# Kernel optimization log

Measured on AMD Instinct MI355X. Metric: run time of the kernel, lower is better.

## Reference

```python
"""Two-layer interleaved hybrid decoder trunk (causal).

Layer 0: macaron half-step SwiGLU -> Griffin recurrent block (RG-LRU) -> macaron half-step SwiGLU.
Layer 1: macaron half-step SwiGLU -> LongNet-style mixture of dilated sliding-window attentions
         (QK-norm, shared T5 relative-position bias, groups merged by softmax denominators) -> half-step SwiGLU.
Input  x: (BATCH, SEQ, D_MODEL) float32.  Output: (BATCH, SEQ, D_MODEL).
"""
import math
import jax, jax.numpy as jnp
from jax import lax

D_MODEL = 1024
BATCH = 8
SEQ = 2048
DEPTH = 2

N_MIXERS = 2
N_A_LAYERS = (DEPTH + 1) // 2
N_B_LAYERS = DEPTH // 2
RMS_EPS = 1e-6

D_FF = 2816
FFN_RES = 0.5

D_RNN = 1280
N_RNN_BLOCKS = 10
RNN_BLOCK = D_RNN // N_RNN_BLOCKS
CONV_WIDTH = 4
LRU_C = 8.0

HEAD_DIM = 64
HEADS_PER_GROUP = D_MODEL // HEAD_DIM
DILATION_GROUPS = ((128, 1), (512, 4), (2048, 16))
N_GROUPS = len(DILATION_GROUPS)
N_ATT_HEADS = N_GROUPS * HEADS_PER_GROUP
QKV_WIDTH = 3 * N_ATT_HEADS * HEAD_DIM
ATT_OUT_WIDTH = HEADS_PER_GROUP * HEAD_DIM
N_BUCKETS = 32
MAX_DISTANCE = 2048


def rms_norm(x, g):
    xf = x.astype(jnp.float32)
    y = xf * lax.rsqrt(jnp.mean(xf * xf, axis=-1, keepdims=True) + RMS_EPS)
    return (y * g.astype(jnp.float32)).astype(x.dtype)


def swiglu(x, w_in, w_out):
    gate, up = jnp.split(x @ w_in, 2, axis=-1)
    return (jax.nn.silu(gate) * up) @ w_out


def rglru_mixer(x, w_in, conv_w, conv_b, w_a, b_a, w_x, b_x, lam, w_out):
    B, S, _ = x.shape
    gate, u = jnp.split(x @ w_in, 2, axis=-1)
    up = jnp.pad(u, ((0, 0), (CONV_WIDTH - 1, 0), (0, 0)))
    conv = conv_b
    for k in range(CONV_WIDTH):
        conv = conv + up[:, k:k + S] * conv_w[k]
    uf = conv.astype(jnp.float32)
    ub = uf.reshape(B, S, N_RNN_BLOCKS, RNN_BLOCK)
    r = jax.nn.sigmoid(jnp.einsum('bsnc,ncd->bsnd', ub, w_a.astype(jnp.float32)).reshape(B, S, D_RNN) + b_a.astype(jnp.float32))
    i = jax.nn.sigmoid(jnp.einsum('bsnc,ncd->bsnd', ub, w_x.astype(jnp.float32)).reshape(B, S, D_RNN) + b_x.astype(jnp.float32))
    log_a = -LRU_C * r * jax.nn.softplus(-lam.astype(jnp.float32))
    a = jnp.exp(log_a)
    b = jnp.sqrt(-jnp.expm1(2.0 * log_a)) * (i * uf)

    def combine(left, right):
        a1, b1 = left
        a2, b2 = right
        return a1 * a2, a2 * b1 + b2

    _, h = lax.associative_scan(combine, (a, b), axis=1)
    y = h.astype(x.dtype) * jax.nn.gelu(gate)
    return y @ w_out


def t5_causal_bucket(dist):
    max_exact = N_BUCKETS // 2
    n = jnp.maximum(dist, 0)
    nf = jnp.maximum(n, 1).astype(jnp.float32)
    large = max_exact + (jnp.log(nf / max_exact) / math.log(MAX_DISTANCE / max_exact) * (N_BUCKETS - max_exact)).astype(jnp.int32)
    large = jnp.minimum(large, N_BUCKETS - 1)
    return jnp.where(n < max_exact, n, large)


def dilated_group(q, k, v, bias_tbl, window, dilation):
    B, S, H, Dh = q.shape
    d = dilation
    blk = window // dilation
    span = d * blk
    Sp = ((S + span - 1) // span) * span
    pad = ((0, 0), (0, Sp - S), (0, 0), (0, 0))
    L = Sp // d
    nb = L // blk

    def to_sub(t):
        t = jnp.pad(t, pad).reshape(B, L, d, H, Dh).transpose(0, 2, 1, 3, 4)
        return t.reshape(B, d, nb, blk, H, Dh)

    def with_prev(t):
        prev = jnp.pad(t, ((0, 0), (0, 0), (1, 0), (0, 0), (0, 0), (0, 0)))[:, :, :-1]
        return jnp.concatenate([prev, t], axis=3)

    qs = to_sub(q).astype(jnp.float32)
    ks = with_prev(to_sub(k)).astype(jnp.float32)
    vs = with_prev(to_sub(v))
    scores = jnp.einsum('brnqhc,brnkhc->brnhqk', qs, ks) * (HEAD_DIM ** -0.5)

    qi = jnp.arange(blk)[:, None]
    kj = jnp.arange(2 * blk)[None, :]
    dist = qi - kj + blk
    band = (dist >= 0) & (dist <= blk)
    key_exists = (jnp.arange(nb)[:, None, None] > 0) | (kj[None] >= blk)
    mask = (band[None] & key_exists)[:, None]
    bias = bias_tbl.astype(jnp.float32)[t5_causal_bucket(dist * d)].transpose(2, 0, 1)
    scores = jnp.where(mask, scores + bias, -jnp.inf)
    lse = jax.nn.logsumexp(scores, axis=-1)
    p = jnp.exp(scores - lse[..., None])
    o = jnp.einsum('brnhqk,brnkhc->brnqhc', p, vs.astype(jnp.float32))
    o = o.reshape(B, d, L, H, Dh).transpose(0, 2, 1, 3, 4).reshape(B, Sp, H, Dh)[:, :S]
    lse = lse.transpose(0, 1, 2, 4, 3).reshape(B, d, L, H).transpose(0, 2, 1, 3).reshape(B, Sp, H)[:, :S]
    return o, lse


def dilated_attention(x, w_qkv, q_gain, k_gain, rel_bias, w_o):
    B, S, _ = x.shape
    qkv = (x @ w_qkv).reshape(B, S, 3, N_GROUPS, HEADS_PER_GROUP, HEAD_DIM)
    q = rms_norm(qkv[:, :, 0], q_gain)
    k = rms_norm(qkv[:, :, 1], k_gain)
    v = qkv[:, :, 2]
    outs, lses = [], []
    for g, (window, dilation) in enumerate(DILATION_GROUPS):
        tbl = rel_bias[:, g * HEADS_PER_GROUP:(g + 1) * HEADS_PER_GROUP]
        o, lse = dilated_group(q[:, :, g], k[:, :, g], v[:, :, g], tbl, window, dilation)
        outs.append(o)
        lses.append(lse)
    wts = jax.nn.softmax(jnp.stack(lses, axis=0), axis=0)
    o = jnp.einsum('gbsh,gbshc->bshc', wts, jnp.stack(outs, axis=0))
    return o.reshape(B, S, ATT_OUT_WIDTH).astype(x.dtype) @ w_o


def setup_inputs(seed: int = 0) -> dict:
    key = jax.random.key(seed)
    ks = jax.random.split(key, 24)
    nrm = jax.random.normal
    f32 = jnp.float32
    x = nrm(ks[0], (BATCH, SEQ, D_MODEL), f32)
    norm_g = 1.0 + 0.05 * nrm(ks[1], (DEPTH, 3, D_MODEL), f32)
    ffn_w_in = nrm(ks[2], (DEPTH, 2, D_MODEL, 2 * D_FF), f32) * D_MODEL ** -0.5
    ffn_w_out = nrm(ks[3], (DEPTH, 2, D_FF, D_MODEL), f32) * D_FF ** -0.5
    rnn_w_in = nrm(ks[4], (N_A_LAYERS, D_MODEL, 2 * D_RNN), f32) * D_MODEL ** -0.5
    rnn_conv_w = nrm(ks[5], (N_A_LAYERS, CONV_WIDTH, D_RNN), f32) * CONV_WIDTH ** -0.5
    rnn_conv_b = 0.02 * nrm(ks[6], (N_A_LAYERS, D_RNN), f32)
    rnn_w_a = nrm(ks[7], (N_A_LAYERS, N_RNN_BLOCKS, RNN_BLOCK, RNN_BLOCK), f32) * RNN_BLOCK ** -0.5
    rnn_b_a = 0.02 * nrm(ks[8], (N_A_LAYERS, D_RNN), f32)
    rnn_w_x = nrm(ks[9], (N_A_LAYERS, N_RNN_BLOCKS, RNN_BLOCK, RNN_BLOCK), f32) * RNN_BLOCK ** -0.5
    rnn_b_x = 0.02 * nrm(ks[10], (N_A_LAYERS, D_RNN), f32)
    a_c = jax.random.uniform(ks[11], (N_A_LAYERS, D_RNN), f32, 0.9, 0.999)
    a_base = a_c ** (1.0 / LRU_C)
    rnn_lambda = jnp.log(a_base) - jnp.log1p(-a_base)
    rnn_w_out = nrm(ks[12], (N_A_LAYERS, D_RNN, D_MODEL), f32) * D_RNN ** -0.5
    att_w_qkv = nrm(ks[13], (N_B_LAYERS, D_MODEL, QKV_WIDTH), f32) * D_MODEL ** -0.5
    att_q_gain = 1.0 + 0.05 * nrm(ks[14], (N_B_LAYERS, HEAD_DIM), f32)
    att_k_gain = 1.0 + 0.05 * nrm(ks[15], (N_B_LAYERS, HEAD_DIM), f32)
    att_w_o = nrm(ks[16], (N_B_LAYERS, ATT_OUT_WIDTH, D_MODEL), f32) * ATT_OUT_WIDTH ** -0.5
    rel_bias = 0.5 * nrm(ks[17], (N_BUCKETS, N_ATT_HEADS), f32)
    return {'x': x, 'norm_g': norm_g, 'ffn_w_in': ffn_w_in, 'ffn_w_out': ffn_w_out,
            'rnn_w_in': rnn_w_in, 'rnn_conv_w': rnn_conv_w, 'rnn_conv_b': rnn_conv_b,
            'rnn_w_a': rnn_w_a, 'rnn_b_a': rnn_b_a, 'rnn_w_x': rnn_w_x, 'rnn_b_x': rnn_b_x,
            'rnn_lambda': rnn_lambda, 'rnn_w_out': rnn_w_out,
            'att_w_qkv': att_w_qkv, 'att_q_gain': att_q_gain, 'att_k_gain': att_k_gain,
            'att_w_o': att_w_o, 'rel_bias': rel_bias}


def reference(x, norm_g, ffn_w_in, ffn_w_out, rnn_w_in, rnn_conv_w, rnn_conv_b,
              rnn_w_a, rnn_b_a, rnn_w_x, rnn_b_x, rnn_lambda, rnn_w_out,
              att_w_qkv, att_q_gain, att_k_gain, att_w_o, rel_bias):
    for layer in range(DEPTH):
        g = norm_g[layer]
        x = x + FFN_RES * swiglu(rms_norm(x, g[0]), ffn_w_in[layer, 0], ffn_w_out[layer, 0])
        h = rms_norm(x, g[1])
        j = layer // N_MIXERS
        if layer % N_MIXERS == 0:
            x = x + rglru_mixer(h, rnn_w_in[j], rnn_conv_w[j], rnn_conv_b[j], rnn_w_a[j], rnn_b_a[j],
                                rnn_w_x[j], rnn_b_x[j], rnn_lambda[j], rnn_w_out[j])
        else:
            x = x + dilated_attention(h, att_w_qkv[j], att_q_gain[j], att_k_gain[j], rel_bias, att_w_o[j])
        x = x + FFN_RES * swiglu(rms_norm(x, g[2]), ffn_w_in[layer, 1], ffn_w_out[layer, 1])
    return x
```

## Files before the change

kernel.hip:

```cpp
#include <hip/hip_runtime.h>
#include <cstdio>
#include <cstdint>

#ifndef SINGLE_LAUNCH
#define SINGLE_LAUNCH 1
#define DUP_MASK 0u
#define DUP_N 1
#define DUP_EXTRA_BARRIERS 0
#define DUP_SKIP_EPI 0
#endif

namespace pg8 {
#define PG8_LAS __attribute__((address_space(3)))
typedef unsigned short bf16_t;
typedef short bf16x8 __attribute__((ext_vector_type(8)));
typedef float f32x4 __attribute__((ext_vector_type(4)));
typedef unsigned u32x4 __attribute__((ext_vector_type(4)));
constexpr int BM = 256, BK = 64, HALF = 128, HTB = HALF * BK * 2, STAGE_BYTES = 8 * HTB, NXCD = 8, WGM = 8;

__host__ __device__ __forceinline__ int lds_byte(int r, int c) { return (r >> 3) * 1024 + (r & 7) * 128 + ((((c >> 3) ^ (r & 7)) & 7) << 4) + (c & 7) * 2; }
__host__ __device__ __forceinline__ void stage_rc(int b, int& R, int& C) { const int sidx = b / 1024, w = b % 1024, rowin = w / 128, pch = (w % 128) / 16; R = sidx * 8 + rowin; C = ((pch ^ rowin) & 7) * 8; }
__host__ __device__ __forceinline__ int perm32(int rho) { const int n = rho >> 4, i = rho & 15; return 8 * (i >> 2) + 4 * n + (i & 3); }

struct Unit { int pm, pn; };
// ... 125 lines not shown
#undef PG8_STAGE
#undef PG8_LDA
#undef PG8_LDB
#undef PG8_MMA
#undef PG8_WAIT_V
#undef PG8_WAIT_L
#undef PG8_BAR
#undef PG8_SCHED
}
}

constexpr int BATCH = 8, SEQ = 2048, D = 1024, M = BATCH * SEQ;
constexpr int FF = 2816, DRNN = 1280, NBLK = 10, RBLK = 128, CONVW = 4;
constexpr int NHEAD = 16, HD = 64, NGRP = 3, NQKV = 9216;
constexpr float RMS_EPS = 1e-6f;
constexpr float LOG2E = 1.4426950408889634f;
constexpr int NWAVES = 8;

typedef unsigned short bf16;
typedef unsigned v4u __attribute__((ext_vector_type(4)));
typedef unsigned v2u __attribute__((ext_vector_type(2)));
typedef float f32x4 __attribute__((ext_vector_type(4)));
#define GAS __attribute__((address_space(1)))
#define LAS __attribute__((address_space(3)))
typedef GAS unsigned gu32;
#define RLX_AGENT __ATOMIC_RELAXED, __HIP_MEMORY_SCOPE_AGENT
#define LDS_WAIT() asm volatile("s_waitcnt lgkmcnt(0)" ::: "memory")

#ifndef RESID_BF16
#define RESID_BF16 1
#endif
constexpr size_t MiB = 1u << 20;
constexpr size_t WS_CTL = 0, CTL_ZERO_BYTES = 1 * MiB;
constexpr size_t WS_SSQ = 1 * MiB;
constexpr size_t WS_BIAS = 2 * MiB;
constexpr size_t WS_XB = 3 * MiB;
constexpr size_t WS_WO = 35 * MiB;
constexpr size_t WS_WQKV = 37 * MiB;
constexpr size_t WS_QKV = 55 * MiB;
constexpr size_t QKV_SLAB = (size_t)M * 1024 * 2;
constexpr size_t WS_LSE = 343 * MiB;
constexpr size_t WS_END = 352 * MiB;
constexpr size_t WS_WIN0 = 55 * MiB, WS_WOUT0 = 66 * MiB, WS_WIN1 = 72 * MiB, WS_WOUT1 = 83 * MiB, WS_WIN2 = 89 * MiB, WS_WOUT2 = 100 * MiB;
constexpr size_t WS_WRIN = 106 * MiB, WS_WROUT = 111 * MiB, WS_WA = 114 * MiB, WS_WX = 114 * MiB + 512 * 1024;
constexpr size_t WS_ACT = 115 * MiB;
constexpr size_t WS_G = 203 * MiB, WS_U = 243 * MiB, WS_Y = 283 * MiB;
constexpr size_t WS_ATT = WS_QKV + 3 * QKV_SLAB;
constexpr size_t WS_WOUT3 = 346 * MiB;
constexpr size_t WS_ACT3 = WS_QKV;
static_assert(WS_Y + (size_t)M * DRNN * 2 <= WS_LSE && WS_ACT + (size_t)M * FF * 2 <= WS_G && WS_WX + 327680 <= WS_ACT, "ws map");
static_assert(WS_QKV + 9 * QKV_SLAB == WS_LSE && WS_LSE + (size_t)3 * M * 16 * 4 <= WS_WOUT3 && WS_WOUT3 + (size_t)D * FF * 2 <= WS_END && RESID_BF16 == 1, "ws map");
constexpr int CW_BAR = 4096;

constexpr int RING_BYTES = 131072, LDSCTL_OFF = RING_BYTES, MISC_OFF = LDSCTL_OFF + 320;
constexpr int RSTD_OFF = RING_BYTES + 1024, RSTD_MAX_UNITS = 9, GAIN_OFF = RSTD_OFF + RSTD_MAX_UNITS * 256 * 4;
constexpr int LDS_BYTES = 147456;
static_assert(GAIN_OFF + 512 <= LDS_BYTES, "LDS map");

#define XB_TMO      128
#define XB_XCNT(j)  (256  + 64 * (j))
#define XB_XSUB(j)  (1280 + 64 * (j))
#define XB_XGEN(j)  (2304 + 64 * (j))
#define XB_TOP      3328
#define XB_TOPGEN   3392
#define XCD_BAR_WORDS 3456
#define XB_SPIN_CAP (1u << 18)
__device__ __forceinline__ unsigned xb_ld(unsigned* p)              { return __hip_atomic_load(p, __ATOMIC_RELAXED, __HIP_MEMORY_SCOPE_AGENT); }
__device__ __forceinline__ unsigned xb_add(unsigned* p, unsigned v) { return __hip_atomic_fetch_add(p, v, __ATOMIC_RELAXED, __HIP_MEMORY_SCOPE_AGENT); }
__device__ __forceinline__ unsigned xb_xcc_id() { return (unsigned)__builtin_amdgcn_s_getreg((3 << 11) | 20) & 0xFu; }
#define XB_SPIN(cond, bar) do { unsigned _sp = 0; while (cond) { __builtin_amdgcn_s_sleep(1); \
    if ((++_sp & 255u) == 0u) { if (xb_ld(&(bar)[XB_TMO])) break; if (_sp > XB_SPIN_CAP) { atomicAdd(&(bar)[XB_TMO], 1u); break; } } } } while (0)
struct XcdBarrier { unsigned* bar; unsigned x; volatile LAS unsigned* st; };
__device__ __forceinline__ XcdBarrier xcd_barrier_post(unsigned* bar, volatile LAS unsigned* st) {
    XcdBarrier b; b.bar = bar; b.x = xb_xcc_id(); b.st = st;
    if (threadIdx.x == 0) (void)xb_add(&bar[XB_XCNT(b.x)], 1u);
    return b;
}
__device__ __forceinline__ void xcd_barrier_complete(unsigned* bar, unsigned x, unsigned& nloc, unsigned& nx) {
    const unsigned G = gridDim.x * gridDim.y * gridDim.z;
    unsigned sum, cnt, mine, sp = 0u;
    for (;;) {
        sum = 0u; cnt = 0u; mine = 0u;
#pragma unroll
        for (unsigned j = 0; j < 16; ++j) { const unsigned c = xb_ld(&bar[XB_XCNT(j)]); sum += c; cnt += (c > 0u) ? 1u : 0u; mine = (j == x) ? c : mine; }
        if (sum == G) break;
        __builtin_amdgcn_s_sleep(1);
        if ((++sp & 255u) == 0u) { if (xb_ld(&bar[XB_TMO])) break; if (sp > XB_SPIN_CAP) { atomicAdd(&bar[XB_TMO], 1u); break; } }
    }
    nloc = mine > 0u ? mine : 1u; nx = cnt > 0u ? cnt : 1u;
}
__device__ __forceinline__ void xcd_barrier(const XcdBarrier& b) {
    asm volatile("s_waitcnt vmcnt(0)" ::: "memory");
    __syncthreads();
    if (threadIdx.x == 0) {
        unsigned* bar = b.bar;
        __builtin_amdgcn_s_waitcnt(0);
        unsigned nloc = b.st[0], nx = b.st[1];
        if (nloc == 0u) { xcd_barrier_complete(bar, b.x, nloc, nx); b.st[0] = nloc; b.st[1] = nx; }
        const unsigned old = xb_add(&bar[XB_XSUB(b.x)], 1u);
        const unsigned gen = old / nloc;
        if (old + 1u == (gen + 1u) * nloc) {
            __builtin_amdgcn_fence(__ATOMIC_RELEASE, "agent");
            asm volatile("s_waitcnt vmcnt(0)" ::: "memory");
            const unsigned og = xb_add(&bar[XB_TOP], 1u);
            const unsigned tg = og / nx;
            if (og + 1u == (tg + 1u) * nx) xb_add(&bar[XB_TOPGEN], 1u);
            else XB_SPIN(xb_ld(&bar[XB_TOPGEN]) == tg, bar);
            __builtin_amdgcn_fence(__ATOMIC_ACQUIRE, "agent");
            xb_add(&bar[XB_XGEN(b.x)], 1u);
            asm volatile("s_waitcnt vmcnt(0)" ::: "memory");
// ... 377 lines not shown
                    const float uf = ufa[cb][e];
                    const float r = fast_sigmoid(acc[0][cb][e] + ba[cb]), ii = fast_sigmoid(acc[1][cb][e] + bx[cb]);
                    const float av = __builtin_amdgcn_exp2f(r * spl[cb]);
                    const float bv = __builtin_amdgcn_sqrtf(fmaxf(1.f - av * av, 0.f)) * (ii * uf);
                    acc[0][cb][e] = av; acc[1][cb][e] = bv;
                }
            float A0[2][4], B0[2][4], A1[2][4], B1[2][4];
            const int par = tile & 1;
#pragma unroll
            for (int cb = 0; cb < 2; ++cb) {
                float Aw = 1.f, Bw = 0.f;
#pragma unroll
                for (int q = 0; q < 4; ++q) {
                    const float a0 = acc[0][cb][4 * q], a1 = acc[0][cb][4 * q + 1], a2 = acc[0][cb][4 * q + 2], a3 = acc[0][cb][4 * q + 3];
                    const float Ag = (a0 * a1) * (a2 * a3);
                    const float Bg = ((acc[1][cb][4 * q] * a1 + acc[1][cb][4 * q + 1]) * a2 + acc[1][cb][4 * q + 2]) * a3 + acc[1][cb][4 * q + 3];
                    const float pA = __shfl_xor(Ag, 32), pB = __shfl_xor(Bg, 32);
                    A0[cb][q] = hh ? pA : Ag; B0[cb][q] = hh ? pB : Bg; A1[cb][q] = hh ? Ag : pA; B1[cb][q] = hh ? Bg : pB;
                    Bw = Bw * A0[cb][q] + B0[cb][q]; Aw *= A0[cb][q]; Bw = Bw * A1[cb][q] + B1[cb][q]; Aw *= A1[cb][q];
                }
                if (hh == 0) { CMP[((par * 2 + 0) * 8 + wave) * 64 + 32 * cb + r32] = Aw; CMP[((par * 2 + 1) * 8 + wave) * 64 + 32 * cb + r32] = Bw; }
            }
            __syncthreads();
#pragma unroll
            for (int cb = 0; cb < 2; ++cb) {
                float h = Ht[cb], hin = 0.f;
#pragma unroll
                for (int v = 0; v < 8; ++v) { const float Av = CMP[((par * 2 + 0) * 8 + v) * 64 + 32 * cb + r32], Bv = CMP[((par * 2 + 1) * 8 + v) * 64 + 32 * cb + r32];
                    hin = (v == wave) ? h : hin; h = Av * h + Bv; }
                Ht[cb] = h;
                float hc = hin;
#pragma unroll
                for (int q = 0; q < 4; ++q) {
                    const float c0 = hc; hc = A0[cb][q] * hc + B0[cb][q]; const float c1 = hc; hc = A1[cb][q] * hc + B1[cb][q];
                    float hv = hh ? c1 : c0;
#pragma unroll
                    for (int i = 0; i < 4; ++i) { const int e = 4 * q + i; hv = acc[0][cb][e] * hv + acc[1][cb][e];
                        const int tl = (e & 3) + 8 * (e >> 2) + 4 * hh;
                        LAS bf16* gp = (LAS bf16*)(wt + tl * 128 + (32 * cb + r32) * 2);
                        *gp = (bf16)f2bf(hv * bf2f(*gp)); }
                }
            }
#pragma unroll
            for (int i = 0; i < 4; ++i) { const v4u w = *(const LAS v4u*)(wt + (8 * i + grow) * 128 + gch * 16);
                *(v4u*)(Y + (unsigned)(((int)tok0 + 8 * i + grow) * DRNN + n * 128 + 64 * half + gch * 8)) = w; }
        }
#undef RM_LOADU
#undef RM_LOADG
    }
    const int nitems = BATCH * NBLK * 2;
    if (C.G > nitems) { if ((int)blockIdx.x >= nitems) convert_mats(C, a, 4, 8, ((int)blockIdx.x - nitems) * NWAVES + wave, (C.G - nitems) * NWAVES); }
    else { __syncthreads(); convert_mats(C, a, 4, 8, (int)blockIdx.x * NWAVES + wave, C.G * NWAVES); }
}
constexpr int AT_EXT = 0, AT_VT = 48 * 192 * 4;
struct AttnUnit { bf16* qbase; const bf16* kres; const bf16* vres; int l0, kb_lo, eoff, g, bh, llin0; };
__device__ __forceinline__ AttnUnit attn_unit(bf16* QKV, int it, int wave) {
    AttnUnit u; const size_t SLAB = (size_t)M * 1024;
    const int g = it >> 9, rem = it & 511, bh = rem >> 2, c4 = (rem + (it >> 8)) & 3, l2d = 2 * g, L = SEQ >> l2d;
    u.g = g; u.bh = bh; u.llin0 = c4 * 512 + wave * 64; u.l0 = u.llin0 & (L - 1); u.kb_lo = (u.l0 - 128) > 0 ? (u.l0 - 128) : 0; u.eoff = (g * 16 + (bh & 15)) * 192;
    u.qbase = QKV + (size_t)g * SLAB + ((size_t)bh * SEQ + u.llin0) * HD;
    u.kres = u.qbase + 3 * SLAB - (size_t)u.l0 * HD; u.vres = u.qbase + 6 * SLAB - (size_t)u.l0 * HD;
    return u;
}
typedef __bf16 bf16x2n __attribute__((ext_vector_type(2)));
__device__ __forceinline__ unsigned cvtpk_n(float lo, float hi) { const f32x2 v = {lo, hi}; return __builtin_bit_cast(unsigned, __builtin_convertvector(v, bf16x2n)); }
#define AT_QBLOCK(QF, O0, O1, MROW, LSUM, EB) do { \
        f32x16 p_; _Pragma("unroll") for (int e = 0; e < 16; ++e) p_[e] = 0.f; \
        _Pragma("unroll") for (int s_ = 0; s_ < 4; ++s_) p_ = __builtin_amdgcn_mfma_f32_32x32x16_bf16(kf[s_], QF[s_], p_, 0, 0, 0); \
        float bm_ = -1e30f; \
        _Pragma("unroll") for (int e = 0; e < 16; ++e) { p_[e] += ext[(EB) - ((e & 3) + 8 * (e >> 2))]; bm_ = fmaxf(bm_, p_[e]); } \
        bm_ = fmaxf(bm_, __shfl_xor(bm_, 32)); \
        const float mn_ = fmaxf(MROW, bm_), alpha_ = __builtin_amdgcn_exp2f(MROW - mn_); MROW = mn_; \
        float ps_ = 0.f; \
        _Pragma("unroll") for (int e = 0; e < 16; ++e) { p_[e] = __builtin_amdgcn_exp2f(p_[e] - mn_); ps_ += p_[e]; } \
        LSUM = LSUM * alpha_ + ps_; \
        _Pragma("unroll") for (int e = 0; e < 16; ++e) { O0[e] *= alpha_; O1[e] *= alpha_; } \
        _Pragma("unroll") for (int s_ = 0; s_ < 2; ++s_) { \
            v4u w_; w_.x = cvtpk_n(p_[8 * s_], p_[8 * s_ + 1]); w_.y = cvtpk_n(p_[8 * s_ + 2], p_[8 * s_ + 3]); w_.z = cvtpk_n(p_[8 * s_ + 4], p_[8 * s_ + 5]); w_.w = cvtpk_n(p_[8 * s_ + 6], p_[8 * s_ + 7]); \
            const bf16x8v pf_ = __builtin_bit_cast(bf16x8v, w_); \
            const v4i16_t a00_ = vtr16(vt + (16 * s_) * 64 + vtr_off), a01_ = vtr16(vt + (16 * s_ + 8) * 64 + vtr_off), a10_ = vtr16(vt + 2048 + (16 * s_) * 64 + vtr_off), a11_ = vtr16(vt + 2048 + (16 * s_ + 8) * 64 + vtr_off); \
            O0 = __builtin_amdgcn_mfma_f32_32x32x16_bf16((bf16x8v){a00_[0], a00_[1], a00_[2], a00_[3], a01_[0], a01_[1], a01_[2], a01_[3]}, pf_, O0, 0, 0, 0); \
            O1 = __builtin_amdgcn_mfma_f32_32x32x16_bf16((bf16x8v){a10_[0], a10_[1], a10_[2], a10_[3], a11_[0], a11_[1], a11_[2], a11_[3]}, pf_, O1, 0, 0, 0); } \
    } while (0)
#define AT_FINISH(O0, O1, MROW, LSUM, QROW0) do { \
        const float ltot_ = LSUM + __shfl_xor(LSUM, 32), inv_ = 1.f / ltot_; \
        _Pragma("unroll") for (int q = 0; q < 4; ++q) { v2u w0_, w1_; \
            w0_.x = cvtpk_n(O0[4 * q] * inv_, O0[4 * q + 1] * inv_); w0_.y = cvtpk_n(O0[4 * q + 2] * inv_, O0[4 * q + 3] * inv_); \
            w1_.x = cvtpk_n(O1[4 * q] * inv_, O1[4 * q + 1] * inv_); w1_.y = cvtpk_n(O1[4 * q + 2] * inv_, O1[4 * q + 3] * inv_); \
            *(LAS v2u*)(kt + r32 * 128 + ((q ^ (r32 & 7)) << 4) + 8 * hh) = w0_; *(LAS v2u*)(kt + r32 * 128 + (((4 + q) ^ (r32 & 7)) << 4) + 8 * hh) = w1_; } \
        if (!dry) { _Pragma("unroll") for (int i = 0; i < 4; ++i) { const v4u w_ = *(const LAS v4u*)(kt + (8 * i + crow8) * 128 + ((cch ^ crow8) << 4)); *(v4u*)(cu.qbase + ((QROW0) + 8 * i + crow8) * HD + cch * 8) = w_; } } \
        if (hh == 0) { const int l2d_ = 2 * cu.g, L_ = SEQ >> l2d_, llin_ = cu.llin0 + (QROW0) + r32, rres_ = llin_ >> (11 - l2d_), l_ = llin_ & (L_ - 1), t_ = (l_ << l2d_) + rres_, row_ = (cu.bh >> 4) * SEQ + t_; \
            LSE[((size_t)cu.g * M + row_) * 16 + (cu.bh & 15)] = MROW + log2f(ltot_); } \
    } while (0)
__device__ __forceinline__ void p_attn(const Ctx& C, const bool dry) {
    bf16* QKV = (bf16*)(C.ws + WS_QKV); float* LSE = (float*)(C.ws + WS_LSE); const float* bt = (const float*)(C.ws + WS_BIAS);
    LAS float* ext = (LAS float*)(C.lds + AT_EXT);
    LAS unsigned char* vt = C.lds + AT_VT + C.wave * 8192; LAS unsigned char* kt = vt + 4096;
    const int lane = C.lane, r32 = lane & 31, hh = lane >> 5, wave = C.wave, tid = C.tid;
    const int crow8 = lane >> 3, cch = lane & 7;
    const int vtr_off = (4 * hh + ((lane & 15) >> 2)) * 64 + ((lane >> 4) & 1) * 32 + (lane & 3) * 8;
    for (int i = tid; i < 48 * 192; i += 512) { const int gh = i / 192, dist = i - gh * 192 - 32; ext[i] = (dist >= 0 && dist <= 128) ? bt[gh * 132 + dist] : -1e30f; }
    __syncthreads();
    const int total = NGRP * BATCH * NHEAD * 4;
    int it = blockIdx.x;
    if (it >= total) return;
    AttnUnit cu = attn_unit(QKV, it, wave), nu = cu;
    v4u kfn[4], vvn[4];
#define AT_LOADKV(U, KB) do { const bf16* kblk_ = (U).kres + (size_t)(KB) * HD; const bf16* vblk_ = (U).vres + (size_t)(KB) * HD; \
        _Pragma("unroll") for (int i_ = 0; i_ < 4; ++i_) { vvn[i_] = *(const v4u*)(vblk_ + (8 * i_ + crow8) * HD + cch * 8); kfn[i_] = *(const v4u*)(kblk_ + (8 * i_ + crow8) * HD + cch * 8); } } while (0)
#define AT_LOADQ(U) do { _Pragma("unroll") for (int i_ = 0; i_ < 8; ++i_) qfn[i_] = *(const v4u*)((U).qbase + (8 * i_ + crow8) * HD + cch * 8); } while (0)
#define AT_TILE2FRAG(RAW, OFS, FR) do { _Pragma("unroll") for (int i_ = 0; i_ < 4; ++i_) *(LAS v4u*)(kt + (8 * i_ + crow8) * 128 + ((cch ^ crow8) << 4)) = RAW[(OFS) + i_]; \
        _Pragma("unroll") for (int s_ = 0; s_ < 4; ++s_) FR[s_] = *(const LAS bf16x8v*)(kt + r32 * 128 + (((2 * s_ + hh) ^ (r32 & 7)) << 4)); } while (0)
    AT_LOADKV(cu, cu.l0 + 32);
    for (;;) {
        bf16x8v qfA[4], qfB[4];
        { v4u qfn[8]; AT_LOADQ(cu); AT_TILE2FRAG(qfn, 0, qfA); AT_TILE2FRAG(qfn, 4, qfB); }
        f32x16 oA0, oA1, oB0, oB1;
#pragma unroll
        for (int e = 0; e < 16; ++e) { oA0[e] = 0.f; oA1[e] = 0.f; oB0[e] = 0.f; oB1[e] = 0.f; }
        float mA = -1e30f, lA = 0.f, mB = -1e30f, lB = 0.f;
        const bool has_next = (it + C.G) < total;
#define AT_STEP(KB, USEA, USEB) do { const int kb_ = (KB); \
            v4u vv[4], kraw[4]; bf16x8v kf[4]; \
            _Pragma("unroll") for (int i = 0; i < 4; ++i) { vv[i] = vvn[i]; kraw[i] = kfn[i]; } \
              \
            if (kb_ - 32 >= cu.kb_lo) { AT_LOADKV(cu, kb_ - 32); } \
            else if (has_next) { nu = attn_unit(QKV, it + C.G, wave); AT_LOADKV(nu, nu.l0 + 32); } \
            _Pragma("unroll") for (int i = 0; i < 4; ++i) *(LAS v4u*)(vt + (cch >> 2) * 2048 + (8 * i + crow8) * 64 + (cch & 3) * 16) = vv[i]; \
            AT_TILE2FRAG(kraw, 0, kf); \
            const int ebA = cu.eoff + cu.l0 + r32 - kb_ - 4 * hh + 32;            \
            if (USEB) { AT_QBLOCK(qfB, oB0, oB1, mB, lB, ebA + 32); } \
            if (USEA) { AT_QBLOCK(qfA, oA0, oA1, mA, lA, ebA); } \
        } while (0)
        AT_STEP(cu.l0 + 32, false, true);
        { const int kb_both_lo = (cu.l0 - 96) > cu.kb_lo ? (cu.l0 - 96) : cu.kb_lo;
          for (int kb = cu.l0; kb >= kb_both_lo; kb -= 32) AT_STEP(kb, true, true); }
        if (cu.l0 >= 128) AT_STEP(cu.l0 - 128, true, false);
#undef AT_STEP
        AT_FINISH(oA0, oA1, mA, lA, 0);
        AT_FINISH(oB0, oB1, mB, lB, 32);
        if (!has_next) break;
        it += C.G; cu = nu;
    }
#undef AT_LOADKV
#undef AT_LOADQ
#undef AT_TILE2FRAG
}
#undef AT_QBLOCK
#undef AT_FINISH
__device__ __forceinline__ void p_merge(const Ctx& C, const Args& a) {
    const bf16* QKV = (const bf16*)(C.ws + WS_QKV); const float* LSE = (const float*)(C.ws + WS_LSE); bf16* ATT = (bf16*)(C.ws + WS_ATT);
    for (int idx = blockIdx.x * 512 + C.tid; idx < M * 16 * 8; idx += C.G * 512) {
        const int ch = idx & 7, h = (idx >> 3) & 15, row = idx >> 7, b = row >> 11, t = row & 2047;
        float ls[3], mxl = -INFINITY;
#pragma unroll
        for (int g = 0; g < 3; ++g) { ls[g] = LSE[((size_t)g * M + row) * 16 + h]; mxl = fmaxf(mxl, ls[g]); }
        float acc[8], wsum = 0.f;
#pragma unroll
        for (int e = 0; e < 8; ++e) acc[e] = 0.f;
#pragma unroll
        for (int g = 0; g < 3; ++g) { const float w = exp2f(ls[g] - mxl); wsum += w; const int l2d = 2 * g, rres = t & ((1 << l2d) - 1), l = t >> l2d, L = SEQ >> l2d;
            const v4u v = *(const v4u*)(QKV + (size_t)g * ((size_t)M * 1024) + ((size_t)(b * 16 + h) * SEQ + rres * L + l) * HD + 8 * ch);
            acc[0] += w * bf_lo(v.x); acc[1] += w * bf_hi(v.x); acc[2] += w * bf_lo(v.y); acc[3] += w * bf_hi(v.y); acc[4] += w * bf_lo(v.z); acc[5] += w * bf_hi(v.z); acc[6] += w * bf_lo(v.w); acc[7] += w * bf_hi(v.w); }
        const float inv = 1.f / wsum; v4u o; o.x = pk2(acc[0] * inv, acc[1] * inv); o.y = pk2(acc[2] * inv, acc[3] * inv); o.z = pk2(acc[4] * inv, acc[5] * inv); o.w = pk2(acc[6] * inv, acc[7] * inv);
        *(v4u*)(ATT + (size_t)row * 1024 + h * 64 + 8 * ch) = o;
    }
}

enum { PH_PROLOGUE = 0, PH_FFN_IN_0, PH_FFN_OUT_0, PH_RNN_IN, PH_RNN_MID, PH_RNN_OUT, PH_FFN_IN_1, PH_FFN_OUT_1,
       PH_FFN_IN_2, PH_FFN_OUT_2, PH_QKV, PH_ATTN, PH_MERGE, PH_WO, PH_FFN_IN_3, PH_FFN_OUT_3, NPHASE };

__global__ void __launch_bounds__(NWAVES * 64, 2) fwd_kernel(Args args) {
    extern __shared__ __attribute__((aligned(16))) unsigned char lds_raw[];
    Ctx C; C.lds = (LAS unsigned char*)lds_raw; C.tid = threadIdx.x; C.lane = C.tid & 63; C.wave = __builtin_amdgcn_readfirstlane(C.tid >> 6);
    C.G = gridDim.x; { const int bx = blockIdx.x; C.vcu = (C.G % 8 == 0) ? (bx % 8) * (C.G / 8) + bx / 8 : bx; }
    C.ws = args.ws;
    volatile LAS unsigned* MISC = (volatile LAS unsigned*)(C.lds + MISC_OFF);
    for (int u = C.tid; u < (LDS_BYTES - LDSCTL_OFF) / 4; u += NWAVES * 64) ((LAS unsigned*)(C.lds + LDSCTL_OFF))[u] = 0u;
    __syncthreads();
    unsigned* ctl = (unsigned*)args.ws;
    XcdBarrier bar; bar.bar = ctl + CW_BAR; bar.x = 0; bar.st = nullptr;
    const bool multi = (args.ph_hi - args.ph_lo) > 1;
    if (multi) bar = xcd_barrier_post(ctl + CW_BAR, MISC + 8);
    for (int ph = args.ph_lo; ph < args.ph_hi; ++ph) {
        for (int rep = ((DUP_MASK >> ph) & 1u) ? DUP_N : 0; rep >= 0; --rep) {
        const bool dry = rep > 0;
        { int t_ = threadIdx.x; asm volatile("" : "+v"(t_)); C.tid = t_; C.lane = t_ & 63; }
        unsigned char* ws = args.ws;
        C.ws = ws; float* ssq = (float*)(ws + WS_SSQ); bf16* xb = (bf16*)(ws + WS_XB);
        switch (ph) {
        case PH_PROLOGUE: p_prologue(C, args); break;
        case PH_FFN_IN_0: case PH_FFN_IN_1: case PH_FFN_IN_2: case PH_FFN_IN_3: {
            if (!dry && ph != PH_FFN_IN_3) { const int f = (ph == PH_FFN_IN_0) ? 1 : (ph == PH_FFN_IN_1) ? 8 : 10, l = (ph == PH_FFN_IN_0) ? 4 : (ph == PH_FFN_IN_1) ? 10 : 12; spare_convert(C, args, f, l, (M / 256) * (2 * FF / 256)); }
            const bf16* Bt = (ph == PH_FFN_IN_3) ? (const bf16*)args.out : (const bf16*)(ws + (ph == PH_FFN_IN_0 ? WS_WIN0 : ph == PH_FFN_IN_1 ? WS_WIN1 : WS_WIN2));
            bf16* act = (bf16*)(ws + (ph == PH_FFN_IN_3 ? WS_ACT3 : WS_ACT));
            pg8::Gemm g{xb, Bt, M, 2 * FF, D}; pg8::StaticOrder S; S.init(M, 2 * FF, C.G, (int)blockIdx.x);
            fill_rstd(C.lds, S, ssq, C.tid);
            EpiSwiGLU E{(const LAS float*)(C.lds + RSTD_OFF), act, dry ? DUP_SKIP_EPI : 0};
            pg8::gemm_phase<EpiSwiGLU, pg8::StaticOrder, true, true>(C.lds, g, S, E);
        } break;
        case PH_FFN_OUT_0: case PH_FFN_OUT_1: case PH_FFN_OUT_2: case PH_FFN_OUT_3: case PH_RNN_OUT: case PH_WO: {
            const bf16* A; const bf16* Bt; int K; float scale = 0.5f; const float* xin = args.out;
            if (ph == PH_FFN_OUT_0) { A = (const bf16*)(ws + WS_ACT); Bt = (const bf16*)(ws + WS_WOUT0); K = FF; xin = args.in[I_X]; }
            else if (ph == PH_FFN_OUT_1) { A = (const bf16*)(ws + WS_ACT); Bt = (const bf16*)(ws + WS_WOUT1); K = FF; }
            else if (ph == PH_FFN_OUT_2) { A = (const bf16*)(ws + WS_ACT); Bt = (const bf16*)(ws + WS_WOUT2); K = FF; }
            else if (ph == PH_FFN_OUT_3) { A = (const bf16*)(ws + WS_ACT3); Bt = (const bf16*)(ws + WS_WOUT3); K = FF; }
            else if (ph == PH_RNN_OUT) { A = (const bf16*)(ws + WS_Y); Bt = (const bf16*)(ws + WS_WROUT); K = DRNN; scale = 1.f; }
            else { A = (const bf16*)(ws + WS_ATT); Bt = (const bf16*)(ws + WS_WO); K = D; scale = 1.f; }
            if (dry && ph != PH_FFN_OUT_0) scale = 0.f;
            float* xo = args.out;
#if RESID_BF16
            if (ph != PH_FFN_OUT_0) xin = nullptr;
            if (ph != PH_FFN_OUT_3 || dry) xo = nullptr;
#endif
            pg8::Gemm g{A, Bt, M, D, K}; pg8::StaticOrder S; S.init(M, D, C.G, (int)blockIdx.x);
            EpiRes E{xin, xo, xb, ssq, scale, dry && DUP_SKIP_EPI};
            pg8::gemm_phase<EpiRes, pg8::StaticOrder, false, true>(C.lds, g, S, E);
        } break;
        case PH_RNN_IN: {
            pg8::Gemm g{xb, (const bf16*)(ws + WS_WRIN), M, 2 * DRNN, D}; pg8::StaticOrder S; S.init(M, 2 * DRNN, C.G, (int)blockIdx.x);
            fill_rstd(C.lds, S, ssq, C.tid);
            EpiRnnIn E{(const LAS float*)(C.lds + RSTD_OFF), (bf16*)(ws + WS_G), (bf16*)(ws + WS_U)};
            pg8::gemm_phase<EpiRnnIn, pg8::StaticOrder, true, true>(C.lds, g, S, E);
        } break;
        case PH_RNN_MID: p_rnn_mid(C, args); break;
        case PH_QKV: {
            pg8::Gemm g{xb, (const bf16*)(ws + WS_WQKV), M, NQKV, D}; pg8::StaticOrder S; S.init(M, NQKV, C.G, (int)blockIdx.x);
            if (C.tid < 128) ((LAS float*)(C.lds + GAIN_OFF))[C.tid] = (C.tid < 64) ? args.in[I_QGAIN][C.tid] * (0.125f * LOG2E) : args.in[I_KGAIN][C.tid - 64];
            fill_rstd(C.lds, S, ssq, C.tid);
            EpiQKV E{(const LAS float*)(C.lds + RSTD_OFF), (const LAS float*)(C.lds + GAIN_OFF), (bf16*)(ws + WS_QKV), dry && DUP_SKIP_EPI};
            pg8::gemm_phase<EpiQKV, pg8::StaticOrder, true, true>(C.lds, g, S, E);
        } break;
        case PH_ATTN: p_attn(C, dry); break;
        case PH_MERGE: p_merge(C, args); break;
        default: break;
        }
        if (dry || ph + 1 < args.ph_hi) xcd_barrier(bar);
        if (ph == 0 && !dry) for (int eb = 0; eb < DUP_EXTRA_BARRIERS; ++eb) xcd_barrier(bar);
        }
    }
}

extern "C" void kernel_launch(void* const* d_in, const int* in_sizes, int n_in, void* d_out, int out_size, void* d_ws, size_t ws_size, hipStream_t stream) {
    static int grid = 0;
    if (grid == 0) {
        if (n_in != 18 || in_sizes[0] != M * D || out_size != M * D || ws_size < WS_END) { fprintf(stderr, "kernel_launch: unexpected shapes (n_in %d, in0 %d, out %d, ws %zu)\n", n_in, n_in > 0 ? in_sizes[0] : -1, out_size, ws_size); grid = -1; return; }
        int dev = 0, cus = 0, per_cu = 0;
        if (hipGetDevice(&dev) != hipSuccess || hipDeviceGetAttribute(&cus, hipDeviceAttributeMultiprocessorCount, dev) != hipSuccess) { fprintf(stderr, "kernel_launch: device query failed\n"); grid = -1; return; }
        if (hipFuncSetAttribute((const void*)fwd_kernel, hipFuncAttributeMaxDynamicSharedMemorySize, LDS_BYTES) != hipSuccess) { fprintf(stderr, "kernel_launch: hipFuncSetAttribute failed\n"); grid = -1; return; }
        if (hipOccupancyMaxActiveBlocksPerMultiprocessor(&per_cu, (const void*)fwd_kernel, NWAVES * 64, LDS_BYTES) != hipSuccess || per_cu < 1) { fprintf(stderr, "kernel_launch: occupancy query says %d blocks per CU\n", per_cu); (void)hipGetLastError(); grid = -1; return; }
        grid = cus;
    }
    if (grid < 0) return;
    if (hipMemsetAsync(d_ws, 0, CTL_ZERO_BYTES, stream) != hipSuccess) { fprintf(stderr, "kernel_launch: memset failed\n"); return; }
    Args a{};
    for (int i = 0; i < 18; ++i) a.in[i] = (const float*)d_in[i];
    a.out = (float*)d_out; a.ws = (unsigned char*)d_ws;
#if SINGLE_LAUNCH
    a.ph_lo = 0; a.ph_hi = NPHASE;
    hipLaunchKernelGGL(fwd_kernel, dim3(grid), dim3(NWAVES * 64), LDS_BYTES, stream, a);
#else
    for (int ph = 0; ph < NPHASE; ++ph) { a.ph_lo = ph; a.ph_hi = ph + 1; hipLaunchKernelGGL(fwd_kernel, dim3(grid), dim3(NWAVES * 64), LDS_BYTES, stream, a); }
#endif
}
```

Measured before the change: 1.682 ms.

## Fuse dilated-group merge into attention phase via LDS accumulation, drop merge phase

Restructures the attention phase so each workgroup processes all three dilation groups for one (batch, head, sequence quarter) and merges them online in LDS using running log-sum-exp weights. The final merged output is written straight to a scratch region in the output buffer, which removes the separate merge phase, its grid barrier, and the LSE and per-group output round trips through global memory. In exchange, groups are processed serially per workgroup with one query block per wave instead of two, adding more __syncthreads. The previous cross-unit K/V prefetch is also lost.

```diff
diff --git a/kernel.hip b/kernel.hip
--- a/kernel.hip
+++ b/kernel.hip
@@ -201,10 +201,11 @@
 static_assert(WS_QKV + 9 * QKV_SLAB == WS_LSE && WS_LSE + (size_t)3 * M * 16 * 4 <= WS_WOUT3 && WS_WOUT3 + (size_t)D * FF * 2 <= WS_END && RESID_BF16 == 1, "ws map");
 constexpr int CW_BAR = 4096;
 
-constexpr int RING_BYTES = 131072, LDSCTL_OFF = RING_BYTES, MISC_OFF = LDSCTL_OFF + 320;
+constexpr int RING_BYTES = 131072;
 constexpr int RSTD_OFF = RING_BYTES + 1024, RSTD_MAX_UNITS = 9, GAIN_OFF = RSTD_OFF + RSTD_MAX_UNITS * 256 * 4;
 constexpr int LDS_BYTES = 147456;
-static_assert(GAIN_OFF + 512 <= LDS_BYTES, "LDS map");
+constexpr int MISC_OFF = LDS_BYTES - 128;
+static_assert(GAIN_OFF + 512 <= LDS_BYTES - 128, "LDS map");
 
 #define XB_TMO      128
 #define XB_XCNT(j)  (256  + 64 * (j))
@@ -688,18 +689,18 @@
     if (C.G > nitems) { if ((int)blockIdx.x >= nitems) convert_mats(C, a, 4, 8, ((int)blockIdx.x - nitems) * NWAVES + wave, (C.G - nitems) * NWAVES); }
     else { __syncthreads(); convert_mats(C, a, 4, 8, (int)blockIdx.x * NWAVES + wave, C.G * NWAVES); }
 }
-constexpr int AT_EXT = 0, AT_VT = 48 * 192 * 4;
-struct AttnUnit { bf16* qbase; const bf16* kres; const bf16* vres; int l0, kb_lo, eoff, g, bh, llin0; };
-__device__ __forceinline__ AttnUnit attn_unit(bf16* QKV, int it, int wave) {
-    AttnUnit u; const size_t SLAB = (size_t)M * 1024;
-    const int g = it >> 9, rem = it & 511, bh = rem >> 2, c4 = (rem + (it >> 8)) & 3, l2d = 2 * g, L = SEQ >> l2d;
-    u.g = g; u.bh = bh; u.llin0 = c4 * 512 + wave * 64; u.l0 = u.llin0 & (L - 1); u.kb_lo = (u.l0 - 128) > 0 ? (u.l0 - 128) : 0; u.eoff = (g * 16 + (bh & 15)) * 192;
-    u.qbase = QKV + (size_t)g * SLAB + ((size_t)bh * SEQ + u.llin0) * HD;
-    u.kres = u.qbase + 3 * SLAB - (size_t)u.l0 * HD; u.vres = u.qbase + 6 * SLAB - (size_t)u.l0 * HD;
+struct AttnUnit { const bf16* qrows; const bf16* kres; const bf16* vres; int l0, kb_lo, eoff; };
+__device__ __forceinline__ AttnUnit attn_unit(const bf16* QKV, int g, int bh, int llin0) {
+    AttnUnit u; const size_t SLAB = (size_t)M * 1024; const int L = SEQ >> (2 * g);
+    u.l0 = llin0 & (L - 1); u.kb_lo = (u.l0 - 128) > 0 ? (u.l0 - 128) : 0; u.eoff = g * 192;
+    u.qrows = QKV + (size_t)g * SLAB + ((size_t)bh * SEQ + llin0) * HD;
+    u.kres = u.qrows + 3 * SLAB - (size_t)u.l0 * HD; u.vres = u.qrows + 6 * SLAB - (size_t)u.l0 * HD;
     return u;
 }
 typedef __bf16 bf16x2n __attribute__((ext_vector_type(2)));
 __device__ __forceinline__ unsigned cvtpk_n(float lo, float hi) { const f32x2 v = {lo, hi}; return __builtin_bit_cast(unsigned, __builtin_convertvector(v, bf16x2n)); }
+constexpr int AT_VT = 0, AT_EXT = 8 * 8192, AT_LACC = AT_EXT + 3 * 192 * 4, AT_OACC = AT_EXT + 4608;
+static_assert(AT_LACC + 512 * 4 <= AT_OACC && AT_OACC + 512 * 128 <= MISC_OFF, "attention LDS map");
 #define AT_QBLOCK(QF, O0, O1, MROW, LSUM, EB) do { \
         f32x16 p_; _Pragma("unroll") for (int e = 0; e < 16; ++e) p_[e] = 0.f; \
         _Pragma("unroll") for (int s_ = 0; s_ < 4; ++s_) p_ = __builtin_amdgcn_mfma_f32_32x32x16_bf16(kf[s_], QF[s_], p_, 0, 0, 0); \
@@ -718,93 +719,79 @@
             O0 = __builtin_amdgcn_mfma_f32_32x32x16_bf16((bf16x8v){a00_[0], a00_[1], a00_[2], a00_[3], a01_[0], a01_[1], a01_[2], a01_[3]}, pf_, O0, 0, 0, 0); \
             O1 = __builtin_amdgcn_mfma_f32_32x32x16_bf16((bf16x8v){a10_[0], a10_[1], a10_[2], a10_[3], a11_[0], a11_[1], a11_[2], a11_[3]}, pf_, O1, 0, 0, 0); } \
     } while (0)
-#define AT_FINISH(O0, O1, MROW, LSUM, QROW0) do { \
-        const float ltot_ = LSUM + __shfl_xor(LSUM, 32), inv_ = 1.f / ltot_; \
-        _Pragma("unroll") for (int q = 0; q < 4; ++q) { v2u w0_, w1_; \
-            w0_.x = cvtpk_n(O0[4 * q] * inv_, O0[4 * q + 1] * inv_); w0_.y = cvtpk_n(O0[4 * q + 2] * inv_, O0[4 * q + 3] * inv_); \
-            w1_.x = cvtpk_n(O1[4 * q] * inv_, O1[4 * q + 1] * inv_); w1_.y = cvtpk_n(O1[4 * q + 2] * inv_, O1[4 * q + 3] * inv_); \
-            *(LAS v2u*)(kt + r32 * 128 + ((q ^ (r32 & 7)) << 4) + 8 * hh) = w0_; *(LAS v2u*)(kt + r32 * 128 + (((4 + q) ^ (r32 & 7)) << 4) + 8 * hh) = w1_; } \
-        if (!dry) { _Pragma("unroll") for (int i = 0; i < 4; ++i) { const v4u w_ = *(const LAS v4u*)(kt + (8 * i + crow8) * 128 + ((cch ^ crow8) << 4)); *(v4u*)(cu.qbase + ((QROW0) + 8 * i + crow8) * HD + cch * 8) = w_; } } \
-        if (hh == 0) { const int l2d_ = 2 * cu.g, L_ = SEQ >> l2d_, llin_ = cu.llin0 + (QROW0) + r32, rres_ = llin_ >> (11 - l2d_), l_ = llin_ & (L_ - 1), t_ = (l_ << l2d_) + rres_, row_ = (cu.bh >> 4) * SEQ + t_; \
-            LSE[((size_t)cu.g * M + row_) * 16 + (cu.bh & 15)] = MROW + log2f(ltot_); } \
+#define AT_COMBINE(MODE, O0, O1, MROW, LSUM, TL) do { \
+        const float ltot_ = LSUM + __shfl_xor(LSUM, 32), inv_ = 1.f / ltot_, lse_ = MROW + log2f(ltot_); const int tl_ = (TL); \
+        LAS unsigned char* orow_ = C.lds + AT_OACC + tl_ * 128; LAS float* lacc_ = (LAS float*)(C.lds + AT_LACC); \
+        float wo_ = 0.f, wn_ = inv_; \
+        if (MODE != 0) { const float lo_ = lacc_[tl_], mx_ = fmaxf(lo_, lse_), eo_ = __builtin_amdgcn_exp2f(lo_ - mx_), en_ = __builtin_amdgcn_exp2f(lse_ - mx_), rs_ = 1.f / (eo_ + en_); \
+            wo_ = eo_ * rs_; wn_ = en_ * rs_ * inv_; if (MODE == 1 && hh == 0) lacc_[tl_] = mx_ + log2f(eo_ + en_); } \
+        else if (hh == 0) lacc_[tl_] = lse_; \
+        _Pragma("unroll") for (int q = 0; q < 4; ++q) { \
+            LAS v2u* p0_ = (LAS v2u*)(orow_ + ((q ^ (tl_ & 7)) << 4) + 8 * hh); LAS v2u* p1_ = (LAS v2u*)(orow_ + (((4 + q) ^ (tl_ & 7)) << 4) + 8 * hh); \
+            float a_[8] = {O0[4 * q] * wn_, O0[4 * q + 1] * wn_, O0[4 * q + 2] * wn_, O0[4 * q + 3] * wn_, O1[4 * q] * wn_, O1[4 * q + 1] * wn_, O1[4 * q + 2] * wn_, O1[4 * q + 3] * wn_}; \
+            if (MODE != 0) { const v2u c0_ = *p0_, c1_ = *p1_; \
+                a_[0] += wo_ * bf_lo(c0_.x); a_[1] += wo_ * bf_hi(c0_.x); a_[2] += wo_ * bf_lo(c0_.y); a_[3] += wo_ * bf_hi(c0_.y); \
+                a_[4] += wo_ * bf_lo(c1_.x); a_[5] += wo_ * bf_hi(c1_.x); a_[6] += wo_ * bf_lo(c1_.y); a_[7] += wo_ * bf_hi(c1_.y); } \
+            v2u w0_, w1_; w0_.x = cvtpk_n(a_[0], a_[1]); w0_.y = cvtpk_n(a_[2], a_[3]); w1_.x = cvtpk_n(a_[4], a_[5]); w1_.y = cvtpk_n(a_[6], a_[7]); \
+            if (MODE != 2) { *p0_ = w0_; *p1_ = w1_; } \
+            else { bf16* g_ = ATT + (size_t)(row0 + tl_) * 1024 + h * 64 + 8 * q + 4 * hh; *(v2u*)g_ = w0_; *(v2u*)(g_ + 32) = w1_; } } \
     } while (0)
-__device__ __forceinline__ void p_attn(const Ctx& C, const bool dry) {
-    bf16* QKV = (bf16*)(C.ws + WS_QKV); float* LSE = (float*)(C.ws + WS_LSE); const float* bt = (const float*)(C.ws + WS_BIAS);
+__device__ __forceinline__ void p_attn(const Ctx& C, bf16* ATT) {
+    const bf16* QKV = (const bf16*)(C.ws + WS_QKV); const float* bt = (const float*)(C.ws + WS_BIAS);
     LAS float* ext = (LAS float*)(C.lds + AT_EXT);
     LAS unsigned char* vt = C.lds + AT_VT + C.wave * 8192; LAS unsigned char* kt = vt + 4096;
-    const int lane = C.lane, r32 = lane & 31, hh = lane >> 5, wave = C.wave, tid = C.tid;
-    const int crow8 = lane >> 3, cch = lane & 7;
-    const int vtr_off = (4 * hh + ((lane & 15) >> 2)) * 64 + ((lane >> 4) & 1) * 32 + (lane & 3) * 8;
-    for (int i = tid; i < 48 * 192; i += 512) { const int gh = i / 192, dist = i - gh * 192 - 32; ext[i] = (dist >= 0 && dist <= 128) ? bt[gh * 132 + dist] : -1e30f; }
-    __syncthreads();
-    const int total = NGRP * BATCH * NHEAD * 4;
-    int it = blockIdx.x;
-    if (it >= total) return;
-    AttnUnit cu = attn_unit(QKV, it, wave), nu = cu;
+    const int wave = C.wave;
     v4u kfn[4], vvn[4];
 #define AT_LOADKV(U, KB) do { const bf16* kblk_ = (U).kres + (size_t)(KB) * HD; const bf16* vblk_ = (U).vres + (size_t)(KB) * HD; \
         _Pragma("unroll") for (int i_ = 0; i_ < 4; ++i_) { vvn[i_] = *(const v4u*)(vblk_ + (8 * i_ + crow8) * HD + cch * 8); kfn[i_] = *(const v4u*)(kblk_ + (8 * i_ + crow8) * HD + cch * 8); } } while (0)
-#define AT_LOADQ(U) do { _Pragma("unroll") for (int i_ = 0; i_ < 8; ++i_) qfn[i_] = *(const v4u*)((U).qbase + (8 * i_ + crow8) * HD + cch * 8); } while (0)
 #define AT_TILE2FRAG(RAW, OFS, FR) do { _Pragma("unroll") for (int i_ = 0; i_ < 4; ++i_) *(LAS v4u*)(kt + (8 * i_ + crow8) * 128 + ((cch ^ crow8) << 4)) = RAW[(OFS) + i_]; \
         _Pragma("unroll") for (int s_ = 0; s_ < 4; ++s_) FR[s_] = *(const LAS bf16x8v*)(kt + r32 * 128 + (((2 * s_ + hh) ^ (r32 & 7)) << 4)); } while (0)
-    AT_LOADKV(cu, cu.l0 + 32);
-    for (;;) {
-        bf16x8v qfA[4], qfB[4];
-        { v4u qfn[8]; AT_LOADQ(cu); AT_TILE2FRAG(qfn, 0, qfA); AT_TILE2FRAG(qfn, 4, qfB); }
-        f32x16 oA0, oA1, oB0, oB1;
-#pragma unroll
-        for (int e = 0; e < 16; ++e) { oA0[e] = 0.f; oA1[e] = 0.f; oB0[e] = 0.f; oB1[e] = 0.f; }
-        float mA = -1e30f, lA = 0.f, mB = -1e30f, lB = 0.f;
-        const bool has_next = (it + C.G) < total;
+#define AT_LOADQFRAG(U, ROW0, FR) do { v4u q_[4]; _Pragma("unroll") for (int i_ = 0; i_ < 4; ++i_) q_[i_] = *(const v4u*)((U).qrows + ((ROW0) + 8 * i_ + crow8) * HD + cch * 8); AT_TILE2FRAG(q_, 0, FR); } while (0)
 #define AT_STEP(KB, USEA, USEB) do { const int kb_ = (KB); \
             v4u vv[4], kraw[4]; bf16x8v kf[4]; \
             _Pragma("unroll") for (int i = 0; i < 4; ++i) { vv[i] = vvn[i]; kraw[i] = kfn[i]; } \
-              \
             if (kb_ - 32 >= cu.kb_lo) { AT_LOADKV(cu, kb_ - 32); } \
-            else if (has_next) { nu = attn_unit(QKV, it + C.G, wave); AT_LOADKV(nu, nu.l0 + 32); } \
             _Pragma("unroll") for (int i = 0; i < 4; ++i) *(LAS v4u*)(vt + (cch >> 2) * 2048 + (8 * i + crow8) * 64 + (cch & 3) * 16) = vv[i]; \
             AT_TILE2FRAG(kraw, 0, kf); \
             const int ebA = cu.eoff + cu.l0 + r32 - kb_ - 4 * hh + 32;            \
-            if (USEB) { AT_QBLOCK(qfB, oB0, oB1, mB, lB, ebA + 32); } \
             if (USEA) { AT_QBLOCK(qfA, oA0, oA1, mA, lA, ebA); } \
         } while (0)
-        AT_STEP(cu.l0 + 32, false, true);
-        { const int kb_both_lo = (cu.l0 - 96) > cu.kb_lo ? (cu.l0 - 96) : cu.kb_lo;
-          for (int kb = cu.l0; kb >= kb_both_lo; kb -= 32) AT_STEP(kb, true, true); }
-        if (cu.l0 >= 128) AT_STEP(cu.l0 - 128, true, false);
+#define AT_ZERO(O0, O1, MR, LS) do { _Pragma("unroll") for (int e = 0; e < 16; ++e) { O0[e] = 0.f; O1[e] = 0.f; } MR = -1e30f; LS = 0.f; } while (0)
+    for (int v = blockIdx.x; v < BATCH * NHEAD * 4; v += C.G) {
+        int tid = C.tid; asm volatile("" : "+v"(tid));
+        const int lane = tid & 63, r32 = lane & 31, hh = lane >> 5;
+        const int crow8 = lane >> 3, cch = lane & 7;
+        const int vtr_off = (4 * hh + ((lane & 15) >> 2)) * 64 + ((lane >> 4) & 1) * 32 + (lane & 3) * 8;
+        const int bh = (v >> 1) & 127, sidx = ((v & 1) << 1) | (v >> 8), s = (sidx == 0) ? 0 : (sidx == 1) ? 3 : (sidx == 2) ? 1 : 2, h = bh & 15;
+        const int row0 = (bh >> 4) * SEQ + 512 * s;
+        __syncthreads();
+        for (int i = tid; i < 3 * 192; i += 512) { const int g = i / 192, dist = i - g * 192 - 32; ext[i] = (dist >= 0 && dist <= 128) ? bt[(g * 16 + h) * 132 + dist] : -1e30f; }
+        __syncthreads();
+        f32x16 oA0, oA1; float mA, lA; bf16x8v qfA[4];
+#pragma unroll 1
+        for (int step = 0; step < 6; ++step) {
+            const int g = step >> 1, j = step & 1;
+            const int llin0 = (g == 0) ? 512 * s + 64 * wave + 32 * j : (g == 1) ? (wave >> 1) * 512 + 128 * s + 64 * (wave & 1) + 32 * j : (2 * wave + j) * 128 + 32 * s;
+            const int tl = (g == 0) ? 64 * wave + 32 * j + r32 : (g == 1) ? 256 * (wave & 1) + (wave >> 1) + 4 * (32 * j + r32) : 16 * r32 + 2 * wave + j;
+            const AttnUnit cu = attn_unit(QKV, g, bh, llin0);
+            AT_LOADKV(cu, cu.l0);
+            AT_LOADQFRAG(cu, 0, qfA);
+            AT_ZERO(oA0, oA1, mA, lA);
+            for (int kb = cu.l0; kb >= cu.kb_lo; kb -= 32) AT_STEP(kb, true, false);
+            AT_COMBINE(g, oA0, oA1, mA, lA, tl);
+            if (j == 1 && g < 2) __syncthreads();
+        }
+    }
+#undef AT_LOADKV
+#undef AT_TILE2FRAG
+#undef AT_LOADQFRAG
 #undef AT_STEP
-        AT_FINISH(oA0, oA1, mA, lA, 0);
-        AT_FINISH(oB0, oB1, mB, lB, 32);
-        if (!has_next) break;
-        it += C.G; cu = nu;
-    }
-#undef AT_LOADKV
-#undef AT_LOADQ
-#undef AT_TILE2FRAG
+#undef AT_ZERO
 }
 #undef AT_QBLOCK
-#undef AT_FINISH
-__device__ __forceinline__ void p_merge(const Ctx& C, const Args& a) {
-    const bf16* QKV = (const bf16*)(C.ws + WS_QKV); const float* LSE = (const float*)(C.ws + WS_LSE); bf16* ATT = (bf16*)(C.ws + WS_ATT);
-    for (int idx = blockIdx.x * 512 + C.tid; idx < M * 16 * 8; idx += C.G * 512) {
-        const int ch = idx & 7, h = (idx >> 3) & 15, row = idx >> 7, b = row >> 11, t = row & 2047;
-        float ls[3], mxl = -INFINITY;
-#pragma unroll
-        for (int g = 0; g < 3; ++g) { ls[g] = LSE[((size_t)g * M + row) * 16 + h]; mxl = fmaxf(mxl, ls[g]); }
-        float acc[8], wsum = 0.f;
-#pragma unroll
-        for (int e = 0; e < 8; ++e) acc[e] = 0.f;
-#pragma unroll
-        for (int g = 0; g < 3; ++g) { const float w = exp2f(ls[g] - mxl); wsum += w; const int l2d = 2 * g, rres = t & ((1 << l2d) - 1), l = t >> l2d, L = SEQ >> l2d;
-            const v4u v = *(const v4u*)(QKV + (size_t)g * ((size_t)M * 1024) + ((size_t)(b * 16 + h) * SEQ + rres * L + l) * HD + 8 * ch);
-            acc[0] += w * bf_lo(v.x); acc[1] += w * bf_hi(v.x); acc[2] += w * bf_lo(v.y); acc[3] += w * bf_hi(v.y); acc[4] += w * bf_lo(v.z); acc[5] += w * bf_hi(v.z); acc[6] += w * bf_lo(v.w); acc[7] += w * bf_hi(v.w); }
-        const float inv = 1.f / wsum; v4u o; o.x = pk2(acc[0] * inv, acc[1] * inv); o.y = pk2(acc[2] * inv, acc[3] * inv); o.z = pk2(acc[4] * inv, acc[5] * inv); o.w = pk2(acc[6] * inv, acc[7] * inv);
-        *(v4u*)(ATT + (size_t)row * 1024 + h * 64 + 8 * ch) = o;
-    }
-}
-
+#undef AT_COMBINE
 enum { PH_PROLOGUE = 0, PH_FFN_IN_0, PH_FFN_OUT_0, PH_RNN_IN, PH_RNN_MID, PH_RNN_OUT, PH_FFN_IN_1, PH_FFN_OUT_1,
-       PH_FFN_IN_2, PH_FFN_OUT_2, PH_QKV, PH_ATTN, PH_MERGE, PH_WO, PH_FFN_IN_3, PH_FFN_OUT_3, NPHASE };
+       PH_FFN_IN_2, PH_FFN_OUT_2, PH_QKV, PH_ATTN, PH_WO, PH_FFN_IN_3, PH_FFN_OUT_3, NPHASE };
 
 __global__ void __launch_bounds__(NWAVES * 64, 2) fwd_kernel(Args args) {
     extern __shared__ __attribute__((aligned(16))) unsigned char lds_raw[];
@@ -812,7 +799,7 @@
     C.G = gridDim.x; { const int bx = blockIdx.x; C.vcu = (C.G % 8 == 0) ? (bx % 8) * (C.G / 8) + bx / 8 : bx; }
     C.ws = args.ws;
     volatile LAS unsigned* MISC = (volatile LAS unsigned*)(C.lds + MISC_OFF);
-    for (int u = C.tid; u < (LDS_BYTES - LDSCTL_OFF) / 4; u += NWAVES * 64) ((LAS unsigned*)(C.lds + LDSCTL_OFF))[u] = 0u;
+    if (C.tid < 32) ((LAS unsigned*)(C.lds + MISC_OFF))[C.tid] = 0u;
     __syncthreads();
     unsigned* ctl = (unsigned*)args.ws;
     XcdBarrier bar; bar.bar = ctl + CW_BAR; bar.x = 0; bar.st = nullptr;
@@ -842,7 +829,7 @@
             else if (ph == PH_FFN_OUT_2) { A = (const bf16*)(ws + WS_ACT); Bt = (const bf16*)(ws + WS_WOUT2); K = FF; }
             else if (ph == PH_FFN_OUT_3) { A = (const bf16*)(ws + WS_ACT3); Bt = (const bf16*)(ws + WS_WOUT3); K = FF; }
             else if (ph == PH_RNN_OUT) { A = (const bf16*)(ws + WS_Y); Bt = (const bf16*)(ws + WS_WROUT); K = DRNN; scale = 1.f; }
-            else { A = (const bf16*)(ws + WS_ATT); Bt = (const bf16*)(ws + WS_WO); K = D; scale = 1.f; }
+            else { A = (const bf16*)args.out + (size_t)8 * 1024 * 1024; Bt = (const bf16*)(ws + WS_WO); K = D; scale = 1.f; }
             if (dry && ph != PH_FFN_OUT_0) scale = 0.f;
             float* xo = args.out;
 #if RESID_BF16
@@ -867,8 +854,7 @@
             EpiQKV E{(const LAS float*)(C.lds + RSTD_OFF), (const LAS float*)(C.lds + GAIN_OFF), (bf16*)(ws + WS_QKV), dry && DUP_SKIP_EPI};
             pg8::gemm_phase<EpiQKV, pg8::StaticOrder, true, true>(C.lds, g, S, E);
         } break;
-        case PH_ATTN: p_attn(C, dry); break;
-        case PH_MERGE: p_merge(C, args); break;
+        case PH_ATTN: if (!dry) p_attn(C, (bf16*)args.out + (size_t)8 * 1024 * 1024); break;
         default: break;
         }
         if (dry || ph + 1 < args.ph_hi) xcd_barrier(bar);
```

Measured after the change: 1.662 ms. Within noise of the previous version (-1.2%).
